# Optimization experiments

Measured on AMD Instinct MI355X. Metric: run time of the kernel, lower is better.

## Reference

```python
"""Two-layer bidirectional hybrid encoder trunk with parallel head groups.

Each layer is a pre-RMSNorm residual block modulated by a per-sequence conditioning
vector c (adaLN shift / scale / gate). One combined input projection feeds three
parallel token mixers that all read the same modulated input:
  A) LongNet-style dilated sliding-window attention with ALiBi; three (window, dilation)
     branches (128,1), (512,4), (2048,16) merged by their softmax denominators,
  B) PoolFormer-style multi-scale centred mean pooling (windows 2,4,8,16) minus identity,
     per-group linear map and per-channel scale,
  C) NATTEN-style 2-D neighbourhood attention over a (ROWS x 64) token grid with a learned
     2-D relative position bias.
Mixer outputs are concatenated over head groups and sent through one output projection,
then a conditioned SwiGLU FFN follows. A final RMSNorm closes the trunk.

Inputs: x (BATCH, SEQ, D_MODEL), c (BATCH, D_MODEL), per-layer stacked weights.
Output: (BATCH, SEQ, D_MODEL).
"""
import jax, jax.numpy as jnp
from jax import lax
import numpy as np

D_MODEL = 1024
BATCH = 8
SEQ = 4096
DEPTH = 2

HEAD_DIM = 64
N_HEADS_A = 6
N_HEADS_C = 6
WIDTH_A = N_HEADS_A * HEAD_DIM
WIDTH_C = N_HEADS_C * HEAD_DIM
WIDTH_B = D_MODEL - WIDTH_A - WIDTH_C
POOL_WINDOWS = (2, 4, 8, 16)
N_POOL_GROUPS = len(POOL_WINDOWS)
POOL_GROUP_DIM = WIDTH_B // N_POOL_GROUPS
DILATED_CONFIGS = ((128, 1), (512, 4), (2048, 16))
GRID_W = 64
NA_ROWS_MAX = 8
NA_COLS = 16
D_FF = -(-(8 * D_MODEL) // (3 * 256)) * 256
PROJ_WIDTH = 3 * WIDTH_A + WIDTH_B + 3 * WIDTH_C
EPS = 1e-6
NEG = -1e30


def rmsnorm(x, g):
    xf = x.astype(jnp.float32)
    y = xf * lax.rsqrt(jnp.mean(xf * xf, axis=-1, keepdims=True) + EPS)
    return (y * g.astype(jnp.float32)).astype(x.dtype)


def to_heads(a, n_heads):
    b, s, _ = a.shape
    return a.reshape(b, s, n_heads, HEAD_DIM).transpose(0, 2, 1, 3)


def from_heads(a):
    b, h, s, d = a.shape
    return a.transpose(0, 2, 1, 3).reshape(b, s, h * d)


def dilated_window_branch(q, k, v, slopes, window, dil):
    """Bidirectional dilated window: query t attends to t + j*dil, |j| <= window/(2*dil).
    Positions are regrouped by t mod dil so the pattern becomes a banded window of
    +-half positions inside each residue subsequence, evaluated on 3-block bands.
    Returns normalised output (B,H,S,hd) and log-sum-exp (B,H,S), both float32."""
    B, H, S, hd = q.shape
    half = window // (2 * dil)
    blk = half
    chunk = dil * blk
    L = -(-S // chunk) * chunk
    n = L // dil
    nb = n // blk

    def prep(a):
        a = jnp.pad(a, ((0, 0), (0, 0), (0, L - S), (0, 0)))
        a = a.reshape(B, H, n, dil, hd).transpose(0, 1, 3, 2, 4)
        return a.reshape(B, H, dil, nb, blk, hd)

    def band(a):
        z = jnp.zeros_like(a[:, :, :, :1])
        prev = jnp.concatenate([z, a[:, :, :, :-1]], axis=3)
        nxt = jnp.concatenate([a[:, :, :, 1:], z], axis=3)
        return jnp.concatenate([prev, a, nxt], axis=4)

    qb = prep(q)
    kn = band(prep(k))
    vn = band(prep(v))

    qi = jnp.arange(nb)[:, None] * blk + jnp.arange(blk)[None, :]
    ki = (jnp.arange(nb)[:, None] - 1) * blk + jnp.arange(3 * blk)[None, :]
    rel = ki[:, None, :] - qi[:, :, None]
    kpos = ki[None] * dil + jnp.arange(dil)[:, None, None]
    kvalid = (ki >= 0)[None] & (kpos < S)
    allowed = (jnp.abs(rel) <= half)[None] & kvalid[:, :, None, :]
    dist = (jnp.abs(rel) * dil).astype(jnp.float32)

    s = jnp.einsum('bhrnqd,bhrnkd->bhrnqk', qb, kn,
                   preferred_element_type=jnp.float32) * (hd ** -0.5)
    s = s - slopes[None, :, None, None, None, None] * dist[None, None, None]
    s = jnp.where(allowed[None, None], s, NEG)
    m = jnp.max(s, axis=-1, keepdims=True)
    p = jnp.exp(s - m)
    den = jnp.sum(p, axis=-1)
    o = jnp.einsum('bhrnqk,bhrnkd->bhrnqd', p.astype(v.dtype), vn,
                   preferred_element_type=jnp.float32) / den[..., None]
    lse = m[..., 0] + jnp.log(den)
    o = o.reshape(B, H, dil, n, hd).transpose(0, 1, 3, 2, 4).reshape(B, H, L, hd)[:, :, :S]
    lse = lse.reshape(B, H, dil, n).transpose(0, 1, 3, 2).reshape(B, H, L)[:, :, :S]
    return o, lse


def dilated_mixture_attention(q, k, v):
    """LongNet mixture of dilations: branch outputs weighted by their softmax denominators."""
    n_h = q.shape[1]
    slopes = 2.0 ** (-8.0 * (jnp.arange(n_h, dtype=jnp.float32) + 1.0) / n_h)
    outs, lses = [], []
    for window, dil in DILATED_CONFIGS:
        o, lse = dilated_window_branch(q, k, v, slopes, window, dil)
        outs.append(o)
        lses.append(lse)
    w = jax.nn.softmax(jnp.stack(lses, axis=0), axis=0)
    return jnp.sum(w[..., None] * jnp.stack(outs, axis=0), axis=0)


def neighbourhood_attention(q, k, v, rpb):
    """2-D neighbourhood attention on the (ROWS, GRID_W) grid; window min(8,ROWS) x 16,
    clamped inside the grid; key/value rows gathered per query row; rpb (H, 15, 31)."""
    B, H, S, hd = q.shape
    R = S // GRID_W
    wr = min(NA_ROWS_MAX, R)
    q = q.reshape(B, H, R, GRID_W, hd)
    k = k.reshape(B, H, R, GRID_W, hd)
    v = v.reshape(B, H, R, GRID_W, hd)
    rows = jnp.arange(R)
    rstart = jnp.clip(rows - wr // 2, 0, R - wr)
    krow = rstart[:, None] + jnp.arange(wr)[None, :]
    kg = k[:, :, krow]
    vg = v[:, :, krow]
    cols = jnp.arange(GRID_W)
    cstart = jnp.clip(cols - NA_COLS // 2, 0, GRID_W - NA_COLS)
    col_in = (cols[None, :] >= cstart[:, None]) & (cols[None, :] < cstart[:, None] + NA_COLS)
    s = jnp.einsum('bhrqd,bhrikd->bhrqik', q, kg,
                   preferred_element_type=jnp.float32) * (hd ** -0.5)
    dr = krow - rows[:, None] + (NA_ROWS_MAX - 1)
    dc = jnp.clip(cols[None, :] - cols[:, None] + NA_COLS - 1, 0, 2 * NA_COLS - 2)
    bias = rpb[:, dr[:, None, :, None], dc[None, :, None, :]]
    s = s + bias[None].astype(jnp.float32)
    s = jnp.where(col_in[:, None, :], s, NEG)
    p = jax.nn.softmax(s, axis=(-2, -1))
    o = jnp.einsum('bhrqik,bhrikd->bhrqd', p.astype(v.dtype), vg,
                   preferred_element_type=jnp.float32)
    return o.reshape(B, H, S, hd)


def multiscale_pool(u, w_pool, pool_scale):
    """Centred mean pooling (valid positions only) minus identity, per-group linear, per-channel scale.
    u: (B,S,WIDTH_B); w_pool: (G,gd,gd); pool_scale: (WIDTH_B,)."""
    B, S, _ = u.shape
    uf = u.astype(jnp.float32)
    csum = jnp.concatenate([jnp.zeros((B, 1, WIDTH_B), jnp.float32), jnp.cumsum(uf, axis=1)], axis=1)
    t = jnp.arange(S)
    outs = []
    for g, w in enumerate(POOL_WINDOWS):
        lo = jnp.clip(t - w // 2, 0, S - 1)
        hi = jnp.clip(t + w // 2 - 1, 0, S - 1)
        seg = csum[:, :, g * POOL_GROUP_DIM:(g + 1) * POOL_GROUP_DIM]
        tot = seg[:, hi + 1] - seg[:, lo]
        cnt = (hi - lo + 1).astype(jnp.float32)
        outs.append(tot / cnt[None, :, None])
    pooled = jnp.concatenate(outs, axis=-1) - uf
    pooled = pooled.reshape(B, S, N_POOL_GROUPS, POOL_GROUP_DIM)
    y = jnp.einsum('bsgc,gcd->bsgd', pooled, w_pool.astype(jnp.float32)).reshape(B, S, WIDTH_B)
    return y * pool_scale.astype(jnp.float32)


def setup_inputs(seed: int = 0) -> dict:
    key = jax.random.key(seed)
    ks = jax.random.split(key, 16)
    f32 = jnp.float32
    nrm = lambda k, shape, sc: jax.random.normal(k, shape, f32) * sc
    return {
        "x": nrm(ks[0], (BATCH, SEQ, D_MODEL), 1.0),
        "c": nrm(ks[1], (BATCH, D_MODEL), 1.0),
        "w_ada": nrm(ks[2], (DEPTH, D_MODEL, 6 * D_MODEL), D_MODEL ** -0.5),
        "b_ada": nrm(ks[3], (DEPTH, 6 * D_MODEL), 0.02),
        "norm_mix": 1.0 + nrm(ks[4], (DEPTH, D_MODEL), 0.05),
        "w_in": nrm(ks[5], (DEPTH, D_MODEL, PROJ_WIDTH), D_MODEL ** -0.5),
        "norm_a_out": 1.0 + nrm(ks[6], (DEPTH, WIDTH_A), 0.05),
        "norm_c_out": 1.0 + nrm(ks[7], (DEPTH, WIDTH_C), 0.05),
        "w_pool": nrm(ks[8], (DEPTH, N_POOL_GROUPS, POOL_GROUP_DIM, POOL_GROUP_DIM), POOL_GROUP_DIM ** -0.5),
        "pool_scale": 1.0 + nrm(ks[9], (DEPTH, WIDTH_B), 0.1),
        "rpb": nrm(ks[10], (DEPTH, N_HEADS_C, 2 * NA_ROWS_MAX - 1, 2 * NA_COLS - 1), 0.1),
        "w_out": nrm(ks[11], (DEPTH, D_MODEL, D_MODEL), D_MODEL ** -0.5),
        "norm_ffn": 1.0 + nrm(ks[12], (DEPTH, D_MODEL), 0.05),
        "w_ffn_in": nrm(ks[13], (DEPTH, D_MODEL, 2 * D_FF), D_MODEL ** -0.5),
        "w_ffn_out": nrm(ks[14], (DEPTH, D_FF, D_MODEL), D_FF ** -0.5),
        "norm_final": 1.0 + nrm(ks[15], (D_MODEL,), 0.05),
    }


def reference(x, c, w_ada, b_ada, norm_mix, w_in, norm_a_out, norm_c_out, w_pool,
              pool_scale, rpb, w_out, norm_ffn, w_ffn_in, w_ffn_out, norm_final):
    dt = x.dtype
    c_act = jax.nn.silu(c)
    splits = np.cumsum([WIDTH_A, WIDTH_A, WIDTH_A, WIDTH_B, WIDTH_C, WIDTH_C]).tolist()
    for l in range(DEPTH):
        mod = c_act @ w_ada[l] + b_ada[l]
        sh1, sc1, g1, sh2, sc2, g2 = jnp.split(mod, 6, axis=-1)

        h = rmsnorm(x, norm_mix[l]) * (1.0 + sc1[:, None]) + sh1[:, None]
        z = h @ w_in[l]
        qa, ka, va, ub, qc, kc, vc = jnp.split(z, splits, axis=-1)

        oa = dilated_mixture_attention(to_heads(qa, N_HEADS_A), to_heads(ka, N_HEADS_A),
                                       to_heads(va, N_HEADS_A))
        oa = rmsnorm(from_heads(oa), norm_a_out[l]).astype(dt)
        ob = multiscale_pool(ub, w_pool[l], pool_scale[l]).astype(dt)
        oc = neighbourhood_attention(to_heads(qc, N_HEADS_C), to_heads(kc, N_HEADS_C),
                                     to_heads(vc, N_HEADS_C), rpb[l])
        oc = rmsnorm(from_heads(oc), norm_c_out[l]).astype(dt)

        mix = jnp.concatenate([oa, ob, oc], axis=-1) @ w_out[l]
        x = x + g1[:, None] * mix

        h2 = rmsnorm(x, norm_ffn[l]) * (1.0 + sc2[:, None]) + sh2[:, None]
        gate, up = jnp.split(h2 @ w_ffn_in[l], 2, axis=-1)
        ffn = (jax.nn.silu(gate) * up) @ w_ffn_out[l]
        x = x + g2[:, None] * ffn
    return rmsnorm(x, norm_final)
```

## Files before the change

kernel.hip:

```cpp
#include <hip/hip_runtime.h>
#include <hip/hip_cooperative_groups.h>
#include <cstdio>
#include <cstdint>
namespace cg = cooperative_groups;
#ifndef MK_PER_PHASE
#define MK_PER_PHASE 0
#endif
namespace pg8 {
#define PG8_LAS __attribute__((address_space(3)))
typedef unsigned short bf16_t;
typedef short bf16x8 __attribute__((ext_vector_type(8)));
typedef float f32x4 __attribute__((ext_vector_type(4)));
typedef unsigned u32x4 __attribute__((ext_vector_type(4)));
constexpr int BM = 256, BK = 64, HALF = 128, HTB = HALF * BK * 2  , STAGE_BYTES = 8 * HTB, NXCD = 8, WGM = 8;

__host__ __device__ __forceinline__ int lds_byte(int r, int c) { const int st = (r >> 4) * 2 + (c >> 5), rr = r & 15, cc = c & 31, ob = rr * 64 + cc * 2; return st * 1024 + (ob ^ (((ob >> 9) & 1) << 5)); }
__host__ __device__ __forceinline__ void stage_rc(int b, int& R, int& C) { const int st = b / 1024, sb = b % 1024, swz = sb ^ (((sb >> 9) & 1) << 5); R = (st >> 1) * 16 + swz / 64; C = (st & 1) * 32 + (swz % 64) / 2; }
__host__ __device__ __forceinline__ int perm32(int rho) { const int n = rho >> 4, i = rho & 15; return 8 * (i >> 2) + 4 * n + (i & 3); }

struct Unit { int pm, pn; };
struct Gemm { const bf16_t* A; const bf16_t* Bt; int M, N, K; };

struct StaticOrder {
    int nM, nN, nwg, G, c;
    __host__ __device__ void init(int M, int N, int G_, int c_) { nM = M / BM; nN = N / BM; nwg = nM * nN; G = G_; c = c_; }
    __host__ __device__ bool next(int i, Unit& u) const {
        const long L = (long)i * G + c; if (L >= nwg) return false;
        int wgid = (int)L; { const int q = nwg / NXCD, r = nwg % NXCD, xcd = wgid % NXCD, off = wgid / NXCD; wgid = (xcd < r ? xcd * (q + 1) : r * (q + 1) + (xcd - r) * q) + off; }
        const int nig = WGM * nN, gid = wgid / nig, fm = gid * WGM, gsz = (nM - fm) < WGM ? (nM - fm) : WGM;
        u.pm = fm + ((wgid % nig) % gsz); u.pn = (wgid % nig) / gsz; return true;
    }
    __device__ __forceinline__ void a_ready(const Unit&) const {}
    __device__ __forceinline__ void done(const Unit&) const {}
};

__device__ __forceinline__ unsigned cvt_pk_bf16(float lo, float hi) { unsigned r; asm volatile("v_cvt_pk_bf16_f32 %0, %1, %2" : "=v"(r) : "v"(lo), "v"(hi)); return r; }
typedef float f32x2 __attribute__((ext_vector_type(2)));
typedef unsigned u32x2 __attribute__((ext_vector_type(2)));
__device__ __forceinline__ float silu_f(float g) { return g * __builtin_amdgcn_rcpf(1.0f + __builtin_amdgcn_exp2f(-1.4426950408889634f * g)); }
struct EpiZH {
    static constexpr bool PERM = true, AFTER_DRAIN = false;
    static constexpr size_t SEG = (size_t)48 * 4096 * 64;
    bf16_t* Zh;
    __device__ __forceinline__ void operator()(const f32x4 (&acc)[2][2][4][2], const Unit& u, int wr, int wc, int fr, int fq) const {
        const int m0 = u.pm * BM, b = m0 >> 12, t0 = (m0 & 4095) + wr * 64 + fr;
#pragma unroll
        for (int bj = 0; bj < 2; ++bj) {
            const int colw = u.pn * BM + bj * HALF + wc * 32;
            bf16_t* dst; int ld; float qs = 1.0f;
            if (colw >= 1152 && colw < 1408) { dst = Zh + 6 * SEG + (size_t)(b * 4096) * 256 + (colw - 1152) + 8 * fq; ld = 256; }
            else { const int cc = colw < 1152 ? colw : colw - 1408, seg = (colw < 1152 ? 0 : 3) + cc / 384, rem = cc % 384, h = rem >> 6, d0 = rem & 63;
                   dst = Zh + (size_t)seg * SEG + (size_t)(b * 6 + h) * 4096 * 64 + d0 + 8 * fq; ld = 64; qs = (seg == 0 || seg == 3) ? 0.125f * 1.4426950408889634f : 1.0f; }
#pragma unroll
            for (int ai = 0; ai < 2; ++ai)
#pragma unroll
                for (int m = 0; m < 4; ++m) { const f32x4 v0 = acc[ai][bj][m][0] * qs, v1 = acc[ai][bj][m][1] * qs;
                    u32x4 w; w.x = cvt_pk_bf16(v0[0], v0[1]); w.y = cvt_pk_bf16(v0[2], v0[3]); w.z = cvt_pk_bf16(v1[0], v1[1]); w.w = cvt_pk_bf16(v1[2], v1[3]);
                    *(u32x4*)(dst + (size_t)(t0 + ai * HALF + m * 16) * ld) = w; } }
    }
};
struct EpiSwiGLU {
    static constexpr bool PERM = true, AFTER_DRAIN = false;
    bf16_t* O; int ldc;
    __device__ __forceinline__ void operator()(const f32x4 (&acc)[2][2][4][2], const Unit& u, int wr, int wc, int fr, int fq) const {
        const int row0 = u.pm * BM + wr * 64 + fr, col0 = u.pn * HALF + wc * 32 + 8 * fq;
#pragma unroll
        for (int ai = 0; ai < 2; ++ai)
#pragma unroll
            for (int m = 0; m < 4; ++m) { bf16_t* rowp = O + (size_t)(row0 + ai * HALF + m * 16) * ldc + col0;
                const f32x4 g0 = acc[ai][0][m][0], g1 = acc[ai][0][m][1], u0 = acc[ai][1][m][0], u1 = acc[ai][1][m][1];
                u32x4 w; w.x = cvt_pk_bf16(silu_f(g0[0]) * u0[0], silu_f(g0[1]) * u0[1]); w.y = cvt_pk_bf16(silu_f(g0[2]) * u0[2], silu_f(g0[3]) * u0[3]);
                w.z = cvt_pk_bf16(silu_f(g1[0]) * u1[0], silu_f(g1[1]) * u1[1]); w.w = cvt_pk_bf16(silu_f(g1[2]) * u1[2], silu_f(g1[3]) * u1[3]);
                *(u32x4*)rowp = w; }
    }
};
template <bool BASE_F32>
struct EpiResid {
    static constexpr bool PERM = true, AFTER_DRAIN = false;
    const void* base; bf16_t* out; const float* gate;
    __device__ __forceinline__ void operator()(const f32x4 (&acc)[2][2][4][2], const Unit& u, int wr, int wc, int fr, int fq) const {
        const int row0 = u.pm * BM + wr * 64 + fr, col0 = u.pn * BM + wc * 32 + 8 * fq;
        const float* gp = gate + (size_t)(u.pm >> 4) * 6144 + col0;
        f32x4 gv[2][2];
#pragma unroll
// ... 51 lines not shown
#define PG8_WAIT_L(n) asm volatile("s_waitcnt lgkmcnt(" #n ")" ::: "memory")
#define PG8_BAR __builtin_amdgcn_s_barrier()
#define PG8_SCHED __builtin_amdgcn_sched_barrier(0)
    Unit cur, nxt; int ui = 0;
    if (!S.next(0, cur)) return;
    f32x4 acc[2][2][4][2];
#pragma unroll
    for (int a = 0; a < 2; ++a)
#pragma unroll
        for (int b = 0; b < 2; ++b)
#pragma unroll
            for (int m = 0; m < 4; ++m)
#pragma unroll
                for (int n = 0; n < 2; ++n) acc[a][b][m][n] = (f32x4){0.f, 0.f, 0.f, 0.f};
    bf16x8 At[4][2], B0[2][2], B1[2][2];
    const char* cA = (const char*)g.A + (size_t)cur.pm * tstep; const char* cB = (const char*)g.Bt + (size_t)cur.pn * tstep;
    S.a_ready(cur);
    if constexpr (SP2) {
        PG8_STAGE(PG8_SB(0, 0), cB, voffB); PG8_STAGE(PG8_SB(0, 1), cB + hstep, voffB); PG8_STAGE(PG8_SA(0, 0), cA, voffA); PG8_STAGE(PG8_SA(0, 1), cA + hstep, voffA);
        if (wr == 1) PG8_BAR;
        PG8_WAIT_V(2); PG8_BAR;
        PG8_STAGE(PG8_SB(1, 0), cB + kstep, voffB); PG8_STAGE(PG8_SA(1, 0), cA + kstep, voffA); PG8_STAGE(PG8_SB(1, 1), cB + hstep + kstep, voffB);
        PG8_WAIT_V(6); PG8_BAR;
    } else {
        PG8_STAGE(PG8_SB(0, 0), cB, voffB); PG8_STAGE(PG8_SA(0, 0), cA, voffA); PG8_STAGE(PG8_SB(0, 1), cB + hstep, voffB); PG8_STAGE(PG8_SA(0, 1), cA + hstep, voffA);
        if (wr == 1) PG8_BAR;
        PG8_WAIT_V(4); PG8_BAR;
        PG8_STAGE(PG8_SB(1, 0), cB + kstep, voffB); PG8_STAGE(PG8_SA(1, 0), cA + kstep, voffA); PG8_STAGE(PG8_SB(1, 1), cB + hstep + kstep, voffB);
        PG8_WAIT_V(6); PG8_BAR;
    }
    for (;;) {
        const bool has_next = S.next(ui + 1, nxt);
        const char* nA = has_next ? (const char*)g.A + (size_t)nxt.pm * tstep : cA; const char* nB = has_next ? (const char*)g.Bt + (size_t)nxt.pn * tstep : cB;
        for (int t = 0; t < nt; t += 2) {
            const bool last = (t == nt - 2);
            const char* a1 = cA + (size_t)(t + 1) * kstep;
            const char* a2 = last ? nA : cA + (size_t)(t + 2) * kstep; const char* b2 = last ? nB : cB + (size_t)(t + 2) * kstep;
            const char* a3 = a2 + kstep; const char* b3 = b2 + kstep;
            if (last && has_next) S.a_ready(nxt);
            if constexpr (SP2) {
            PG8_LDB(B0, 0, 0); PG8_LDB(B1, 0, 1); PG8_SCHED; PG8_LDA(At, 0, 0); PG8_STAGE(PG8_SA(1, 1), a1 + hstep, voffA);
            PG8_WAIT_V(8); PG8_WAIT_L(0); PG8_BAR; PG8_MMA(0, 0, At, B0); PG8_MMA(0, 1, At, B1); PG8_BAR; PG8_SCHED;
            PG8_LDA(At, 0, 1); PG8_STAGE(PG8_SB(0, 0), b2, voffB); PG8_STAGE(PG8_SB(0, 1), b2 + hstep, voffB); PG8_STAGE(PG8_SA(0, 0), a2, voffA);
            PG8_WAIT_V(8); PG8_WAIT_L(0); PG8_BAR; PG8_MMA(1, 0, At, B0); PG8_MMA(1, 1, At, B1); PG8_BAR; PG8_SCHED;
            PG8_LDB(B0, 1, 0); PG8_LDB(B1, 1, 1); PG8_SCHED; PG8_LDA(At, 1, 0); PG8_STAGE(PG8_SA(0, 1), a2 + hstep, voffA);
            PG8_WAIT_V(8); PG8_WAIT_L(0); PG8_BAR; PG8_MMA(0, 0, At, B0); PG8_MMA(0, 1, At, B1); PG8_BAR; PG8_SCHED;
            PG8_LDA(At, 1, 1); PG8_STAGE(PG8_SB(1, 0), b3, voffB); PG8_STAGE(PG8_SB(1, 1), b3 + hstep, voffB); PG8_STAGE(PG8_SA(1, 0), a3, voffA);
            PG8_WAIT_V(8); PG8_WAIT_L(0); PG8_BAR; PG8_MMA(1, 0, At, B0); PG8_MMA(1, 1, At, B1); PG8_BAR; PG8_SCHED;
// ... 56 lines not shown
typedef unsigned u32x4 __attribute__((ext_vector_type(4)));
typedef unsigned u32x2 __attribute__((ext_vector_type(2)));

constexpr int NWAVES = 8, NTHR = 512;
constexpr int NB = 8, SEQ = 4096, DM = 1024, MTOK = NB * SEQ, PW = 2560, FF = 2816, NLAYER = 2;
constexpr int LDS_BYTES = 163840;
constexpr int LDS_XB_OFF = 159744;
constexpr float EPS = 1e-6f, LOG2E = 1.4426950408889634f, LN2 = 0.6931471805599453f;
constexpr size_t MiB = 1u << 20;
constexpr size_t WS_MOD = 0;
constexpr size_t WS_BAR = 512 * 1024;
constexpr size_t WS_W = 1 * MiB, W_LAYER = 24 * MiB;
constexpr size_t W_IN = 0, W_OUT = 5 * MiB, W_FI = 7 * MiB, W_FO = 18 * MiB;
constexpr size_t WS_H = 49 * MiB;
constexpr size_t WS_Z = 113 * MiB;
constexpr size_t ZSEG = (size_t)48 * 4096 * 64;
constexpr size_t WS_MIX = 273 * MiB;
constexpr size_t WS_ACT = 113 * MiB;
constexpr size_t WS_OBR = 337 * MiB, OBR_STRIDE = 24 * MiB;
constexpr size_t WS_LSE = 433 * MiB;
constexpr size_t WS_X = 440 * MiB;
constexpr size_t WS_END = 504 * MiB;
static_assert(WS_ACT + (size_t)MTOK * FF * 2 <= WS_OBR && WS_Z + (size_t)MTOK * PW * 2 <= WS_MIX && W_FO + (size_t)DM * FF * 2 <= W_LAYER, "ws map");

__device__ __forceinline__ float wave_sum(float v) {
#pragma unroll
    for (int o = 1; o < 64; o <<= 1) v += __shfl_xor(v, o);
    return v;
}
__device__ __forceinline__ unsigned f2bf(float f) { unsigned u = __builtin_bit_cast(unsigned, f); return (u + 0x7fffu + ((u >> 16) & 1u)) >> 16; }
__device__ __forceinline__ unsigned pk2(float lo, float hi) { return f2bf(lo) | (f2bf(hi) << 16); }
__device__ __forceinline__ float bf_lo(unsigned w) { return __builtin_bit_cast(float, w << 16); }
__device__ __forceinline__ float bf_hi(unsigned w) { return __builtin_bit_cast(float, w & 0xffff0000u); }
#define LDS_WAIT() asm volatile("s_waitcnt lgkmcnt(0)" ::: "memory")

struct Args {
    const float *x, *c, *w_ada, *b_ada, *norm_mix, *w_in, *norm_a_out, *norm_c_out, *w_pool, *pool_scale, *rpb, *w_out, *norm_ffn, *w_ffn_in, *w_ffn_out, *norm_final;
    float* out; unsigned char* ws; int ph_lo, ph_hi;
// ... 119 lines not shown
                float y[8];
#pragma unroll
                for (int e = 0; e < 4; ++e) { const unsigned w = raw[r][j][e]; y[2 * e] = bf_lo(w) * rstd[r] * gg[2 * e]; y[2 * e + 1] = bf_hi(w) * rstd[r] * gg[2 * e + 1]; }
                if (!FINAL) {
#pragma unroll
                    for (int e = 0; e < 8; ++e) y[e] = y[e] * aa[e] + bb[e]; }
                if (FINAL) { float* o = outF + (size_t)(m + r) * DM + col; *(f32x4*)o = (f32x4){y[0], y[1], y[2], y[3]}; *(f32x4*)(o + 4) = (f32x4){y[4], y[5], y[6], y[7]}; }
                else { u32x4 w; w.x = pk2(y[0], y[1]); w.y = pk2(y[2], y[3]); w.z = pk2(y[4], y[5]); w.w = pk2(y[6], y[7]); *(u32x4*)(H + (size_t)(m + r) * DM + col) = w; } } }
#pragma unroll
        for (int r = 0; r < NR; ++r) { raw[r][0] = nxt[r][0]; raw[r][1] = nxt[r][1]; }
    }
#undef NRB_ROW
}
#define LDS_BARRIER() asm volatile("s_waitcnt lgkmcnt(0)\n\ts_barrier" ::: "memory")
__device__ __forceinline__ void pool_phase(const Args& a, int l, LAS unsigned char* lds, int tid, int vb) {
    const bf16_t* UB = (const bf16_t*)(a.ws + WS_Z) + 6 * ZSEG; bf16_t* MIX = (bf16_t*)(a.ws + WS_MIX);
    constexpr int PLP = 528, WTP = 144;
    LAS bf16_t* us = (LAS bf16_t*)lds;
    LAS unsigned char* plb = lds + 40960;
    LAS unsigned char* wt = lds + 40960 + 64 * PLP;
    static_assert(40960 + 64 * PLP + 256 * WTP <= 131072, "pool LDS map");
    const int G = gridDim.x; const bool xa = (G == 256);
    int unit = xa ? (vb & 7) * 64 + (vb >> 3) : vb; const int ustep = xa ? 32 : G, uend = xa ? (vb & 7) * 64 + 64 : 512;
    if (unit >= uend) return;
    const int c = tid & 255, g = c >> 6, th = tid >> 8, hw = 1 << g;
    const int wave = tid >> 6, lane = tid & 63, r = lane & 31, hh = lane >> 5, mg = wave & 3, mt = wave >> 2;
    { const float* wp = a.w_pool + (size_t)l * 4 * 4096;
      for (int i = tid; i < 4 * 4096; i += NTHR) { const int gg = i >> 12, cc = (i >> 6) & 63, dd = i & 63; *(LAS bf16_t*)(wt + (gg * 64 + dd) * WTP + cc * 2) = (bf16_t)f2bf(wp[i]); } }
    const float psc0 = a.pool_scale[l * 256 + mg * 64 + r], psc1 = a.pool_scale[l * 256 + mg * 64 + 32 + r];
    u32x4 pre[5];
#define POOL_LOAD(unit_) do { const int b_ = (unit_) >> 6, t0_ = ((unit_) & 63) * 64; _Pragma("unroll") for (int i_ = 0; i_ < 5; ++i_) { const int q_ = tid + NTHR * i_, rr_ = q_ >> 5, ch_ = q_ & 31, t_ = t0_ - 8 + rr_; \
        pre[i_] = (u32x4){0u, 0u, 0u, 0u}; if (t_ >= 0 && t_ < SEQ) pre[i_] = *(const u32x4*)(UB + (size_t)(b_ * SEQ + t_) * 256 + ch_ * 8); } } while (0)
    POOL_LOAD(unit);
#define US(row_) __builtin_bit_cast(float, (unsigned)us[(row_) * 256 + c] << 16)
    for (; unit < uend; unit += ustep) {
        const int b = unit >> 6, t0 = (unit & 63) * 64;
        LDS_BARRIER();
#pragma unroll
        for (int i = 0; i < 5; ++i) { const int q = tid + NTHR * i, rr = q >> 5, ch = q & 31; *(LAS u32x4*)(us + rr * 256 + ch * 8) = pre[i]; }
        LDS_BARRIER();
        if (unit + ustep < uend) POOL_LOAD(unit + ustep);
        { const int tt0 = th * 32; float s = 0.f;
          for (int q = tt0 + 8 - hw; q <= tt0 + 8 + hw - 1; ++q) s += US(q);
          for (int tt = tt0; tt < tt0 + 32; tt += 4) {
              float av[4], bv[4], cv[4], ic[4];
#pragma unroll
              for (int e = 0; e < 4; ++e) { av[e] = US(tt + e + 8 + hw); bv[e] = US(tt + e + 8 - hw); cv[e] = US(tt + e + 8);
                  const int t = t0 + tt + e; int lo = t - hw; if (lo < 0) lo = 0; int hi = t + hw - 1; if (hi > SEQ - 1) hi = SEQ - 1; ic[e] = __builtin_amdgcn_rcpf((float)(hi - lo + 1)); }
#pragma unroll
              for (int e = 0; e < 4; ++e) { *(LAS bf16_t*)(plb + (tt + e) * PLP + c * 2) = (bf16_t)f2bf(s * ic[e] - cv[e]); s += av[e] - bv[e]; } } }
        LDS_BARRIER();
        {
          const LAS unsigned char* ap = plb + (32 * mt + r) * PLP + (mg * 64 + 8 * hh) * 2;
          const LAS unsigned char* bp = wt + (mg * 64 + r) * WTP + (8 * hh) * 2;
          f32x16 y0, y1;
#pragma unroll
          for (int i = 0; i < 16; ++i) { y0[i] = 0.f; y1[i] = 0.f; }
#pragma unroll
          for (int s4 = 0; s4 < 4; ++s4) { const bf16x8 af = *(const LAS bf16x8*)(ap + 32 * s4), b0 = *(const LAS bf16x8*)(bp + 32 * s4), b1 = *(const LAS bf16x8*)(bp + 32 * WTP + 32 * s4);
              y0 = __builtin_amdgcn_mfma_f32_32x32x16_bf16(af, b0, y0, 0, 0, 0); y1 = __builtin_amdgcn_mfma_f32_32x32x16_bf16(af, b1, y1, 0, 0, 0); }
          bf16_t* op = MIX + (size_t)(b * SEQ + t0 + 32 * mt + 4 * hh) * DM + 384 + mg * 64 + r;
#pragma unroll
          for (int i = 0; i < 16; ++i) { const int tk = (i & 3) + 8 * (i >> 2); op[(size_t)tk * DM] = (bf16_t)f2bf(y0[i] * psc0); op[(size_t)tk * DM + 32] = (bf16_t)f2bf(y1[i] * psc1); } }
    }
#undef US
#undef POOL_LOAD
    __syncthreads();
}

constexpr int VP = 144;
constexpr int KT_OFF = 0, VT_OFF = 384 * VP, RPB_OFF = 2 * 384 * VP, QT_OFF = 121856;
static_assert(RPB_OFF + 6 * 15 * 31 * 4 <= QT_OFF && QT_OFF + 256 * VP <= LDS_XB_OFF, "attention LDS map");
struct PassDesc { int mode, b, h, ls, res, i0, r0, sub; };
#define D_KRLO(d_) rstart_of((d_).r0)
#define D_KRHI(d_) (rstart_of((d_).r0 + 3) + 7)
__device__ __forceinline__ int rstart_of(int r) { int s = r - 4; return s < 0 ? 0 : (s > 56 ? 56 : s); }
// ... 1 lines not shown
constexpr int NA_UNITS = 48 * 3 * 16, NC_UNITS = 48 * 16;

__device__ __forceinline__ void get_pass(int s, int nA, PassDesc& d, int vb) {
    const int x = vb & 7, li = vb >> 3, G = gridDim.x; const bool xa = (G == 256);
    d.mode = 0; d.b = 0; d.h = 0; d.ls = 0; d.res = 0; d.i0 = 0; d.r0 = 0; d.sub = 0;
    if (s < nA) { const int ia = xa ? li + 32 * s : vb + s * G, bh = (xa ? 6 * x : 0) + ia / 48, u = ia % 48, br = u >> 4, q = u & 15; d.mode = 0; d.b = bh / 6; d.h = bh % 6; d.ls = 2 * br;
        const int cpr = 16 >> d.ls;
        d.res = q / cpr; d.i0 = (q % cpr) * 256; }
    else { const int c = s - nA, ic = xa ? li + 32 * (c >> 1) : vb + (c >> 1) * G, bh = (xa ? 6 * x : 0) + ic / 16, quad = ic & 15; d.mode = 1; d.b = bh / 6; d.h = bh % 6; d.sub = c & 1; d.r0 = 4 * quad; }
}
__device__ __forceinline__ int pass_qtok(const PassDesc& d, int wave, int lane) {
    const int r = lane & 31;
    return d.mode == 0 ? (((d.i0 + 32 * wave + r) << d.ls) + d.res) : ((d.r0 + 2 * (wave >> 2) + (r >> 4)) * 64 + 16 * (wave & 3) + (r & 15));
}
__device__ __forceinline__ void attn_load_kv(const PassDesc& d, const bf16_t* Z, int tid, u32x4 (&kr)[6], u32x4 (&vr)[6]) {
    const bf16_t* Kb = Z + (size_t)(d.mode == 0 ? 1 : 4) * ZSEG + (size_t)(d.b * 6 + d.h) * SEQ * 64;
    const int n = SEQ >> d.ls;
    int tq_ = tid; asm volatile("" : "+v"(tq_));
#pragma unroll
    for (int i = 0; i < 6; ++i) { const int q = tq_ + NTHR * i, row = q >> 3, ch = q & 7; int tok;
        if (d.mode == 0) { int j = d.i0 - 64 + row; j = j < 0 ? 0 : (j > n - 1 ? n - 1 : j); tok = (j << d.ls) + d.res; }
        else { const int krhi_ = D_KRHI(d); int kr_ = D_KRLO(d) + 6 * d.sub + (row >> 6); kr_ = kr_ > krhi_ ? krhi_ : kr_; tok = kr_ * 64 + (row & 63); }
        const bf16_t* p = Kb + tok * 64 + ch * 8; kr[i] = *(const u32x4*)p; vr[i] = *(const u32x4*)(p + ZSEG); }
}
__device__ __forceinline__ void attn_load_q(const PassDesc& d, const bf16_t* Z, int wave, int lane, bf16x8 (&qf)[4]) {
    const bf16_t* qp = Z + (size_t)(d.mode == 0 ? 0 : 3) * ZSEG + ((size_t)(d.b * 6 + d.h) * SEQ + pass_qtok(d, wave, lane)) * 64 + 8 * (lane >> 5);
#pragma unroll
    for (int s = 0; s < 4; ++s) qf[s] = *(const bf16x8*)(qp + 16 * s);
}
__device__ __forceinline__ void attn_stage(LAS unsigned char* lds, int tid, const u32x4 (&kr)[6], const u32x4 (&vr)[6], const bf16x8 (&qf)[4]) {
    { const int wave_ = tid >> 6, lane_ = tid & 63; LAS unsigned char* qp_ = lds + QT_OFF + (32 * wave_ + (lane_ & 31)) * VP + 16 * (lane_ >> 5);
#pragma unroll
      for (int s_ = 0; s_ < 4; ++s_) *(LAS bf16x8*)(qp_ + 32 * s_) = qf[s_]; }
    int ts_ = tid; asm volatile("" : "+v"(ts_));
#pragma unroll
    for (int i = 0; i < 6; ++i) { const int q = ts_ + NTHR * i, row = q >> 3, ch = q & 7;
        *(LAS u32x4*)(lds + KT_OFF + row * VP + ch * 16) = kr[i]; *(LAS u32x4*)(lds + VT_OFF + row * VP + ch * 16) = vr[i]; }
}

struct AttnLane { int r, hh, n, qi, rq, cq, cstart, rs, kc0; float slope2, mid, hwid; };

// ... 118 lines not shown
        attn_stage(lds, tid, kr, vr, qc);
        LDS_BARRIER();
        if (s + 1 < npass) { get_pass(s + 1, nA, nxt, vb); attn_load_kv(nxt, Z, tid, kr, vr); attn_load_q(nxt, Z, wave, lane, qc); }
        if (cur.mode == 0 || cur.sub == 0) { m = -1e30f; lsum = 0.f;
#pragma unroll
            for (int i = 0; i < 16; ++i) { o0[i] = 0.f; o1[i] = 0.f; } }
        if (cur.mode == 0) attn_compute<0>(cur, lds, rpbl, m, lsum, o0, o1, wave, lane);
        else attn_compute<1>(cur, lds, rpbl, m, lsum, o0, o1, wave, lane);
        if (cur.mode == 0 || cur.sub == 1) attn_final(a, cur, m, lsum, o0, o1, wave, lane);
        cur = nxt;
    }
    __syncthreads();
}

__device__ __forceinline__ void phase_combine(const Args& a, int l, int lane, int gw, int NGW) {
    const bf16_t* __restrict__ OB = (const bf16_t*)(a.ws + WS_OBR); const float* __restrict__ LSE = (const float*)(a.ws + WS_LSE); bf16_t* __restrict__ MIX = (bf16_t*)(a.ws + WS_MIX);
    constexpr size_t OS = OBR_STRIDE / 2; constexpr int NT = 4;
    const bool act = lane < 48; const int ch = act ? 8 * lane : 0, hd = ch >> 6;
    float ga[8], gc[8];
    { const f32x4 a0 = *(const f32x4*)(a.norm_a_out + l * 384 + ch), a1 = *(const f32x4*)(a.norm_a_out + l * 384 + ch + 4), c0 = *(const f32x4*)(a.norm_c_out + l * 384 + ch), c1 = *(const f32x4*)(a.norm_c_out + l * 384 + ch + 4);
#pragma unroll
      for (int e = 0; e < 4; ++e) { ga[e] = a0[e]; ga[4 + e] = a1[e]; gc[e] = c0[e]; gc[4 + e] = c1[e]; } }
    for (int cj = 0; 16 * (gw + NGW * (cj >> 2)) < MTOK; ++cj) {
        const int tok0 = 16 * (gw + NGW * (cj >> 2)) + NT * (cj & 3);
        u32x4 w[NT][4]; float ls[NT][3];
#pragma unroll
        for (int t = 0; t < NT; ++t) { const size_t tok = tok0 + t;
#pragma unroll
            for (int br = 0; br < 4; ++br) w[t][br] = *(const u32x4*)(OB + br * OS + tok * 384 + ch);
#pragma unroll
            for (int br = 0; br < 3; ++br) ls[t][br] = LSE[((size_t)br * MTOK + tok) * 6 + hd]; }
#pragma unroll
        for (int t = 0; t < NT; ++t) { const size_t tok = tok0 + t;
            const float l0 = ls[t][0], l1 = ls[t][1], l2 = ls[t][2];
            const float mx = fmaxf(l0, fmaxf(l1, l2)), e0 = __expf(l0 - mx), e1 = __expf(l1 - mx), e2 = __expf(l2 - mx), inv = 1.0f / (e0 + e1 + e2);
            float va[8], vc[8]; float ssa = 0.f, ssc = 0.f;
#pragma unroll
            for (int e = 0; e < 4; ++e) { const unsigned w0 = w[t][0][e], w1 = w[t][1][e], w2 = w[t][2][e], w3 = w[t][3][e];
                va[2 * e] = (e0 * bf_lo(w0) + e1 * bf_lo(w1) + e2 * bf_lo(w2)) * inv; va[2 * e + 1] = (e0 * bf_hi(w0) + e1 * bf_hi(w1) + e2 * bf_hi(w2)) * inv;
                vc[2 * e] = bf_lo(w3); vc[2 * e + 1] = bf_hi(w3);
                ssa += va[2 * e] * va[2 * e] + va[2 * e + 1] * va[2 * e + 1]; ssc += vc[2 * e] * vc[2 * e] + vc[2 * e + 1] * vc[2 * e + 1]; }
            if (!act) { ssa = 0.f; ssc = 0.f; }
            const float ra = 1.0f / sqrtf(wave_sum(ssa) * (1.0f / 384.0f) + EPS), rc = 1.0f / sqrtf(wave_sum(ssc) * (1.0f / 384.0f) + EPS);
            if (act) { u32x4 oa, oc;
#pragma unroll
                for (int e = 0; e < 4; ++e) { oa[e] = pk2(va[2 * e] * ra * ga[2 * e], va[2 * e + 1] * ra * ga[2 * e + 1]); oc[e] = pk2(vc[2 * e] * rc * gc[2 * e], vc[2 * e + 1] * rc * gc[2 * e + 1]); }
                *(u32x4*)(MIX + tok * DM + ch) = oa; *(u32x4*)(MIX + tok * DM + 640 + ch) = oc; } }
    }
}

#define XB_TMO      128
#define XB_XCNT(j)  (256  + 64 * (j))
#define XB_XSUB(j)  (1280 + 64 * (j))
#define XB_XGEN(j)  (2304 + 64 * (j))
#define XB_TOP      3328
#define XB_TOPGEN   3392
#define XCD_BAR_WORDS 3456
#define XB_SPIN_CAP (1u << 18)

__device__ __forceinline__ unsigned xb_ld(unsigned* p)              { return __hip_atomic_load(p, __ATOMIC_RELAXED, __HIP_MEMORY_SCOPE_AGENT); }
__device__ __forceinline__ unsigned xb_add(unsigned* p, unsigned v) { return __hip_atomic_fetch_add(p, v, __ATOMIC_RELAXED, __HIP_MEMORY_SCOPE_AGENT); }
__device__ __forceinline__ unsigned xb_xcc_id() { return (unsigned)__builtin_amdgcn_s_getreg((3 << 11) | 20) & 0xFu; }
// ... 94 lines not shown
    for (int it = 0; it < n_it; ++it) {
        const int ph = a.ph_lo + (REPM ? (it >> 1) : it);
        if (REPM && (it & 1) && !((ph >= 1 && ph < N_PHASES - 1 && ((REPM >> ((ph - 1) & 7)) & 1u)) || (ph == 0 && (REPM & 0x100u)))) continue;
        const bool dummy = REPM && (it & 1);
        if (it == 1) xcd_barrier(xbar);
        const bool regular = it >= 1 && __builtin_amdgcn_readfirstlane((int)xst[3]) != 0;
        if (it > 1) { if (regular) xcd_barrier_local(xbar); else xcd_barrier(xbar); }
        const int vb = regular ? __builtin_amdgcn_readfirstlane((int)(xst[2] * 8u + xbar.x)) : (int)blockIdx.x;
        int tid = threadIdx.x; asm volatile("" : "+v"(tid));
        const int lane = tid & 63, wave = __builtin_amdgcn_readfirstlane(tid >> 6);
        const int NGW = gridDim.x * NWAVES, gw = (gridDim.x == 256) ? 256 * (vb & 7) + 8 * (vb >> 3) + wave : vb * NWAVES + wave;
        if (ph == 0) { if (PHM & 1) phase_p0(a, lds, tid, lane, wave); continue; }
        if (ph == N_PHASES - 1) { if (PHM & 2) norm_rows_bf<true>((const bf16_t*)(a.ws + WS_X), a.norm_final, nullptr, nullptr, nullptr, a.out, gw, NGW, lane); continue; }
        const int l = (ph - 1) >> 3, k = (ph - 1) & 7;
        const float* modl = (const float*)(a.ws + WS_MOD) + (size_t)l * NB * 6144;
        bf16_t* H = (bf16_t*)(a.ws + WS_H); bf16_t* Z = (bf16_t*)(a.ws + WS_Z); bf16_t* MIX = (bf16_t*)(a.ws + WS_MIX); bf16_t* ACT = (bf16_t*)(a.ws + WS_ACT);
        const unsigned char* wl = a.ws + WS_W + (size_t)l * W_LAYER;
        bf16_t* XS = (bf16_t*)(a.ws + WS_X);
        if (k == 0) { if (PHM & 4) { if (l == 0) norm_rows<false>(a.x, a.norm_mix + l * DM, modl + 1024, modl, H, nullptr, gw, NGW, lane);
                                         else norm_rows_bf<false>(XS, a.norm_mix + l * DM, modl + 1024, modl, H, nullptr, gw, NGW, lane); } }
        else if (k == 1) { if (PHM & 8) { pg8::Gemm g{H, (const bf16_t*)(wl + W_IN), MTOK, PW, DM}; pg8::StaticOrder S; S.init(MTOK, PW, gridDim.x, vb);
            pg8::EpiZH E{Z}; pg8::gemm_phase<pg8::EpiZH, pg8::StaticOrder, true, true>(lds, g, S, E, tid); } }
        else if (k == 2) { if (PHM & 16) phase_mix(a, l, lds, tid, lane, wave, vb); }
        else if (k == 3) { if (PHM & 32) phase_combine(a, l, lane, gw, NGW); }
        else if (k == 4) { if (PHM & 64) { pg8::Gemm g{MIX, (const bf16_t*)(wl + W_OUT), MTOK, DM, DM}; pg8::StaticOrder S; S.init(MTOK, DM, gridDim.x, vb);
            if (l == 0) { pg8::EpiResid<true> E{a.x, dummy ? (bf16_t*)(a.ws + 337 * MiB) : XS, modl + 2048}; pg8::gemm_phase<pg8::EpiResid<true>, pg8::StaticOrder, true, true>(lds, g, S, E, tid); }
            else { pg8::EpiResid<false> E{XS, XS, modl + 2048}; pg8::gemm_phase<pg8::EpiResid<false>, pg8::StaticOrder, true, true>(lds, g, S, E, tid); } } }
        else if (k == 5) { if (PHM & 128) norm_rows_bf<false>(XS, a.norm_ffn + l * DM, modl + 4096, modl + 3072, H, nullptr, gw, NGW, lane); }
        else if (k == 6) { if (PHM & 256) { pg8::Gemm g{H, (const bf16_t*)(wl + W_FI), MTOK, 2 * FF, DM}; pg8::StaticOrder S; S.init(MTOK, 2 * FF, gridDim.x, vb);
            pg8::EpiSwiGLU E{ACT, FF}; pg8::gemm_phase<pg8::EpiSwiGLU, pg8::StaticOrder, true, true>(lds, g, S, E, tid); } }
        else { if (PHM & 512) { pg8::Gemm g{ACT, (const bf16_t*)(wl + W_FO), MTOK, DM, FF}; pg8::StaticOrder S; S.init(MTOK, DM, gridDim.x, vb);
            pg8::EpiResid<false> E{XS, dummy ? (bf16_t*)(a.ws + 337 * MiB) : XS, modl + 5120}; pg8::gemm_phase<pg8::EpiResid<false>, pg8::StaticOrder, true, true>(lds, g, S, E, tid); } }
    }
}

extern "C" void kernel_launch(void* const* d_in, const int* in_sizes, int n_in, void* d_out, int out_size, void* d_ws, size_t ws_size, hipStream_t stream) {
    static int grid = 0;
    if (grid == 0) {
        if (n_in != 16 || out_size != MTOK * DM || ws_size < WS_END) { fprintf(stderr, "kernel_launch: unexpected shapes (n_in %d out %d ws %zu)\n", n_in, out_size, ws_size); grid = -1; return; }
        int dev = 0, cus = 0, per_cu = 0;
        hipGetDevice(&dev); hipDeviceGetAttribute(&cus, hipDeviceAttributeMultiprocessorCount, dev);
        if (hipFuncSetAttribute((const void*)fwd_mega, hipFuncAttributeMaxDynamicSharedMemorySize, LDS_BYTES) != hipSuccess) { fprintf(stderr, "kernel_launch: hipFuncSetAttribute failed\n"); grid = -1; return; }
        if (hipOccupancyMaxActiveBlocksPerMultiprocessor(&per_cu, (const void*)fwd_mega, NTHR, LDS_BYTES) != hipSuccess || per_cu < 1) { fprintf(stderr, "kernel_launch: occupancy query says %d\n", per_cu); per_cu = 1; }
        (void)hipGetLastError();
        grid = cus * (per_cu > 1 ? 1 : per_cu);
    }
// ... 18 lines not shown
```

Before: 1.938 ms.

## Regroup Z, MIX and ACT workspace buffers into per-batch contiguous blocks

```diff
diff --git a/kernel.hip b/kernel.hip
--- a/kernel.hip
+++ b/kernel.hip
@@ -19,7 +19,7 @@
 __host__ __device__ __forceinline__ int perm32(int rho) { const int n = rho >> 4, i = rho & 15; return 8 * (i >> 2) + 4 * n + (i & 3); }
 
 struct Unit { int pm, pn; };
-struct Gemm { const bf16_t* A; const bf16_t* Bt; int M, N, K; };
+struct Gemm { const bf16_t* A; const bf16_t* Bt; int M, N, K; size_t agap; };
 
 struct StaticOrder {
     int nM, nN, nwg, G, c;
@@ -40,7 +40,7 @@
 __device__ __forceinline__ float silu_f(float g) { return g * __builtin_amdgcn_rcpf(1.0f + __builtin_amdgcn_exp2f(-1.4426950408889634f * g)); }
 struct EpiZH {
     static constexpr bool PERM = true, AFTER_DRAIN = false;
-    static constexpr size_t SEG = (size_t)48 * 4096 * 64;
+    static constexpr size_t SEG = (size_t)6 * 4096 * 64, BLK = (size_t)14 << 20;
     bf16_t* Zh;
     __device__ __forceinline__ void operator()(const f32x4 (&acc)[2][2][4][2], const Unit& u, int wr, int wc, int fr, int fq) const {
         const int m0 = u.pm * BM, b = m0 >> 12, t0 = (m0 & 4095) + wr * 64 + fr;
@@ -48,9 +48,9 @@
         for (int bj = 0; bj < 2; ++bj) {
             const int colw = u.pn * BM + bj * HALF + wc * 32;
             bf16_t* dst; int ld; float qs = 1.0f;
-            if (colw >= 1152 && colw < 1408) { dst = Zh + 6 * SEG + (size_t)(b * 4096) * 256 + (colw - 1152) + 8 * fq; ld = 256; }
+            if (colw >= 1152 && colw < 1408) { dst = Zh + (size_t)b * BLK + 6 * SEG + (colw - 1152) + 8 * fq; ld = 256; }
             else { const int cc = colw < 1152 ? colw : colw - 1408, seg = (colw < 1152 ? 0 : 3) + cc / 384, rem = cc % 384, h = rem >> 6, d0 = rem & 63;
-                   dst = Zh + (size_t)seg * SEG + (size_t)(b * 6 + h) * 4096 * 64 + d0 + 8 * fq; ld = 64; qs = (seg == 0 || seg == 3) ? 0.125f * 1.4426950408889634f : 1.0f; }
+                   dst = Zh + (size_t)b * BLK + (size_t)seg * SEG + (size_t)h * 4096 * 64 + d0 + 8 * fq; ld = 64; qs = (seg == 0 || seg == 3) ? 0.125f * 1.4426950408889634f : 1.0f; }
 #pragma unroll
             for (int ai = 0; ai < 2; ++ai)
 #pragma unroll
@@ -61,13 +61,13 @@
 };
 struct EpiSwiGLU {
     static constexpr bool PERM = true, AFTER_DRAIN = false;
-    bf16_t* O; int ldc;
+    bf16_t* O; int ldc; size_t ogap;
     __device__ __forceinline__ void operator()(const f32x4 (&acc)[2][2][4][2], const Unit& u, int wr, int wc, int fr, int fq) const {
         const int row0 = u.pm * BM + wr * 64 + fr, col0 = u.pn * HALF + wc * 32 + 8 * fq;
 #pragma unroll
         for (int ai = 0; ai < 2; ++ai)
 #pragma unroll
-            for (int m = 0; m < 4; ++m) { bf16_t* rowp = O + (size_t)(row0 + ai * HALF + m * 16) * ldc + col0;
+            for (int m = 0; m < 4; ++m) { bf16_t* rowp = O + (size_t)(row0 + ai * HALF + m * 16) * ldc + (size_t)(u.pm >> 4) * ogap + col0;
                 const f32x4 g0 = acc[ai][0][m][0], g1 = acc[ai][0][m][1], u0 = acc[ai][1][m][0], u1 = acc[ai][1][m][1];
                 u32x4 w; w.x = cvt_pk_bf16(silu_f(g0[0]) * u0[0], silu_f(g0[1]) * u0[1]); w.y = cvt_pk_bf16(silu_f(g0[2]) * u0[2], silu_f(g0[3]) * u0[3]);
                 w.z = cvt_pk_bf16(silu_f(g1[0]) * u1[0], silu_f(g1[1]) * u1[1]); w.w = cvt_pk_bf16(silu_f(g1[2]) * u1[2], silu_f(g1[3]) * u1[3]);
@@ -149,7 +149,7 @@
 #pragma unroll
                 for (int n = 0; n < 2; ++n) acc[a][b][m][n] = (f32x4){0.f, 0.f, 0.f, 0.f};
     bf16x8 At[4][2], B0[2][2], B1[2][2];
-    const char* cA = (const char*)g.A + (size_t)cur.pm * tstep; const char* cB = (const char*)g.Bt + (size_t)cur.pn * tstep;
+    const char* cA = (const char*)g.A + (size_t)cur.pm * tstep + (size_t)(cur.pm >> 4) * g.agap * 2; const char* cB = (const char*)g.Bt + (size_t)cur.pn * tstep;
     S.a_ready(cur);
     if constexpr (SP2) {
         PG8_STAGE(PG8_SB(0, 0), cB, voffB); PG8_STAGE(PG8_SB(0, 1), cB + hstep, voffB); PG8_STAGE(PG8_SA(0, 0), cA, voffA); PG8_STAGE(PG8_SA(0, 1), cA + hstep, voffA);
@@ -166,7 +166,7 @@
     }
     for (;;) {
         const bool has_next = S.next(ui + 1, nxt);
-        const char* nA = has_next ? (const char*)g.A + (size_t)nxt.pm * tstep : cA; const char* nB = has_next ? (const char*)g.Bt + (size_t)nxt.pn * tstep : cB;
+        const char* nA = has_next ? (const char*)g.A + (size_t)nxt.pm * tstep + (size_t)(nxt.pm >> 4) * g.agap * 2 : cA; const char* nB = has_next ? (const char*)g.Bt + (size_t)nxt.pn * tstep : cB;
         for (int t = 0; t < nt; t += 2) {
             const bool last = (t == nt - 2);
             const char* a1 = cA + (size_t)(t + 1) * kstep;
@@ -253,14 +253,17 @@
 constexpr size_t W_IN = 0, W_OUT = 5 * MiB, W_FI = 7 * MiB, W_FO = 18 * MiB;
 constexpr size_t WS_H = 49 * MiB;
 constexpr size_t WS_Z = 113 * MiB;
-constexpr size_t ZSEG = (size_t)48 * 4096 * 64;
-constexpr size_t WS_MIX = 273 * MiB;
-constexpr size_t WS_ACT = 113 * MiB;
+constexpr size_t BLK_E = (size_t)14 * MiB;
+constexpr size_t ZSEG = (size_t)6 * 4096 * 64;
+constexpr size_t UB_OFF_E = 6 * ZSEG;
+constexpr size_t MIX_OFF_E = (size_t)10 * MiB;
+constexpr size_t MIX_GAP_E = BLK_E - (size_t)4096 * 1024;
+constexpr size_t ACT_GAP_E = BLK_E - (size_t)4096 * 2816;
 constexpr size_t WS_OBR = 337 * MiB, OBR_STRIDE = 24 * MiB;
 constexpr size_t WS_LSE = 433 * MiB;
 constexpr size_t WS_X = 440 * MiB;
 constexpr size_t WS_END = 504 * MiB;
-static_assert(WS_ACT + (size_t)MTOK * FF * 2 <= WS_OBR && WS_Z + (size_t)MTOK * PW * 2 <= WS_MIX && W_FO + (size_t)DM * FF * 2 <= W_LAYER, "ws map");
+static_assert(WS_Z + 8 * BLK_E * 2 <= WS_OBR && UB_OFF_E + (size_t)4096 * 256 <= MIX_OFF_E && MIX_OFF_E + (size_t)4096 * 1024 <= BLK_E && (size_t)4096 * 2816 <= BLK_E && W_FO + (size_t)DM * FF * 2 <= W_LAYER, "ws map");
 
 __device__ __forceinline__ float wave_sum(float v) {
 #pragma unroll
@@ -410,7 +413,7 @@
 }
 #define LDS_BARRIER() asm volatile("s_waitcnt lgkmcnt(0)\n\ts_barrier" ::: "memory")
 __device__ __forceinline__ void pool_phase(const Args& a, int l, LAS unsigned char* lds, int tid, int vb) {
-    const bf16_t* UB = (const bf16_t*)(a.ws + WS_Z) + 6 * ZSEG; bf16_t* MIX = (bf16_t*)(a.ws + WS_MIX);
+    const bf16_t* UB = (const bf16_t*)(a.ws + WS_Z) + UB_OFF_E; bf16_t* MIX = (bf16_t*)(a.ws + WS_Z) + MIX_OFF_E;
     constexpr int PLP = 528, WTP = 144;
     LAS bf16_t* us = (LAS bf16_t*)lds;
     LAS unsigned char* plb = lds + 40960;
@@ -426,7 +429,7 @@
     const float psc0 = a.pool_scale[l * 256 + mg * 64 + r], psc1 = a.pool_scale[l * 256 + mg * 64 + 32 + r];
     u32x4 pre[5];
 #define POOL_LOAD(unit_) do { const int b_ = (unit_) >> 6, t0_ = ((unit_) & 63) * 64; _Pragma("unroll") for (int i_ = 0; i_ < 5; ++i_) { const int q_ = tid + NTHR * i_, rr_ = q_ >> 5, ch_ = q_ & 31, t_ = t0_ - 8 + rr_; \
-        pre[i_] = (u32x4){0u, 0u, 0u, 0u}; if (t_ >= 0 && t_ < SEQ) pre[i_] = *(const u32x4*)(UB + (size_t)(b_ * SEQ + t_) * 256 + ch_ * 8); } } while (0)
+        pre[i_] = (u32x4){0u, 0u, 0u, 0u}; if (t_ >= 0 && t_ < SEQ) pre[i_] = *(const u32x4*)(UB + (size_t)b_ * BLK_E + (size_t)t_ * 256 + ch_ * 8); } } while (0)
     POOL_LOAD(unit);
 #define US(row_) __builtin_bit_cast(float, (unsigned)us[(row_) * 256 + c] << 16)
     for (; unit < uend; unit += ustep) {
@@ -455,7 +458,7 @@
 #pragma unroll
           for (int s4 = 0; s4 < 4; ++s4) { const bf16x8 af = *(const LAS bf16x8*)(ap + 32 * s4), b0 = *(const LAS bf16x8*)(bp + 32 * s4), b1 = *(const LAS bf16x8*)(bp + 32 * WTP + 32 * s4);
               y0 = __builtin_amdgcn_mfma_f32_32x32x16_bf16(af, b0, y0, 0, 0, 0); y1 = __builtin_amdgcn_mfma_f32_32x32x16_bf16(af, b1, y1, 0, 0, 0); }
-          bf16_t* op = MIX + (size_t)(b * SEQ + t0 + 32 * mt + 4 * hh) * DM + 384 + mg * 64 + r;
+          bf16_t* op = MIX + (size_t)b * BLK_E + (size_t)(t0 + 32 * mt + 4 * hh) * DM + 384 + mg * 64 + r;
 #pragma unroll
           for (int i = 0; i < 16; ++i) { const int tk = (i & 3) + 8 * (i >> 2); op[(size_t)tk * DM] = (bf16_t)f2bf(y0[i] * psc0); op[(size_t)tk * DM + 32] = (bf16_t)f2bf(y1[i] * psc1); } }
     }
@@ -487,7 +490,7 @@
     return d.mode == 0 ? (((d.i0 + 32 * wave + r) << d.ls) + d.res) : ((d.r0 + 2 * (wave >> 2) + (r >> 4)) * 64 + 16 * (wave & 3) + (r & 15));
 }
 __device__ __forceinline__ void attn_load_kv(const PassDesc& d, const bf16_t* Z, int tid, u32x4 (&kr)[6], u32x4 (&vr)[6]) {
-    const bf16_t* Kb = Z + (size_t)(d.mode == 0 ? 1 : 4) * ZSEG + (size_t)(d.b * 6 + d.h) * SEQ * 64;
+    const bf16_t* Kb = Z + (size_t)d.b * BLK_E + (size_t)(d.mode == 0 ? 1 : 4) * ZSEG + (size_t)d.h * SEQ * 64;
     const int n = SEQ >> d.ls;
     int tq_ = tid; asm volatile("" : "+v"(tq_));
 #pragma unroll
@@ -497,7 +500,7 @@
         const bf16_t* p = Kb + tok * 64 + ch * 8; kr[i] = *(const u32x4*)p; vr[i] = *(const u32x4*)(p + ZSEG); }
 }
 __device__ __forceinline__ void attn_load_q(const PassDesc& d, const bf16_t* Z, int wave, int lane, bf16x8 (&qf)[4]) {
-    const bf16_t* qp = Z + (size_t)(d.mode == 0 ? 0 : 3) * ZSEG + ((size_t)(d.b * 6 + d.h) * SEQ + pass_qtok(d, wave, lane)) * 64 + 8 * (lane >> 5);
+    const bf16_t* qp = Z + (size_t)d.b * BLK_E + (size_t)(d.mode == 0 ? 0 : 3) * ZSEG + ((size_t)d.h * SEQ + pass_qtok(d, wave, lane)) * 64 + 8 * (lane >> 5);
 #pragma unroll
     for (int s = 0; s < 4; ++s) qf[s] = *(const bf16x8*)(qp + 16 * s);
 }
@@ -646,7 +649,7 @@
 }
 
 __device__ __forceinline__ void phase_combine(const Args& a, int l, int lane, int gw, int NGW) {
-    const bf16_t* __restrict__ OB = (const bf16_t*)(a.ws + WS_OBR); const float* __restrict__ LSE = (const float*)(a.ws + WS_LSE); bf16_t* __restrict__ MIX = (bf16_t*)(a.ws + WS_MIX);
+    const bf16_t* __restrict__ OB = (const bf16_t*)(a.ws + WS_OBR); const float* __restrict__ LSE = (const float*)(a.ws + WS_LSE); bf16_t* __restrict__ MIX = (bf16_t*)(a.ws + WS_Z) + MIX_OFF_E;
     constexpr size_t OS = OBR_STRIDE / 2; constexpr int NT = 4;
     const bool act = lane < 48; const int ch = act ? 8 * lane : 0, hd = ch >> 6;
     float ga[8], gc[8];
@@ -677,7 +680,7 @@
             if (act) { u32x4 oa, oc;
 #pragma unroll
                 for (int e = 0; e < 4; ++e) { oa[e] = pk2(va[2 * e] * ra * ga[2 * e], va[2 * e + 1] * ra * ga[2 * e + 1]); oc[e] = pk2(vc[2 * e] * rc * gc[2 * e], vc[2 * e + 1] * rc * gc[2 * e + 1]); }
-                *(u32x4*)(MIX + tok * DM + ch) = oa; *(u32x4*)(MIX + tok * DM + 640 + ch) = oc; } }
+                bf16_t* mp = MIX + (tok >> 12) * BLK_E + (tok & 4095) * DM + ch; *(u32x4*)mp = oa; *(u32x4*)(mp + 640) = oc; } }
     }
 }
 
@@ -802,22 +805,22 @@
         if (ph == N_PHASES - 1) { if (PHM & 2) norm_rows_bf<true>((const bf16_t*)(a.ws + WS_X), a.norm_final, nullptr, nullptr, nullptr, a.out, gw, NGW, lane); continue; }
         const int l = (ph - 1) >> 3, k = (ph - 1) & 7;
         const float* modl = (const float*)(a.ws + WS_MOD) + (size_t)l * NB * 6144;
-        bf16_t* H = (bf16_t*)(a.ws + WS_H); bf16_t* Z = (bf16_t*)(a.ws + WS_Z); bf16_t* MIX = (bf16_t*)(a.ws + WS_MIX); bf16_t* ACT = (bf16_t*)(a.ws + WS_ACT);
+        bf16_t* H = (bf16_t*)(a.ws + WS_H); bf16_t* Z = (bf16_t*)(a.ws + WS_Z); bf16_t* MIX = (bf16_t*)(a.ws + WS_Z) + MIX_OFF_E; bf16_t* ACT = (bf16_t*)(a.ws + WS_Z);
         const unsigned char* wl = a.ws + WS_W + (size_t)l * W_LAYER;
         bf16_t* XS = (bf16_t*)(a.ws + WS_X);
         if (k == 0) { if (PHM & 4) { if (l == 0) norm_rows<false>(a.x, a.norm_mix + l * DM, modl + 1024, modl, H, nullptr, gw, NGW, lane);
                                          else norm_rows_bf<false>(XS, a.norm_mix + l * DM, modl + 1024, modl, H, nullptr, gw, NGW, lane); } }
-        else if (k == 1) { if (PHM & 8) { pg8::Gemm g{H, (const bf16_t*)(wl + W_IN), MTOK, PW, DM}; pg8::StaticOrder S; S.init(MTOK, PW, gridDim.x, vb);
+        else if (k == 1) { if (PHM & 8) { pg8::Gemm g{H, (const bf16_t*)(wl + W_IN), MTOK, PW, DM, 0}; pg8::StaticOrder S; S.init(MTOK, PW, gridDim.x, vb);
             pg8::EpiZH E{Z}; pg8::gemm_phase<pg8::EpiZH, pg8::StaticOrder, true, true>(lds, g, S, E, tid); } }
         else if (k == 2) { if (PHM & 16) phase_mix(a, l, lds, tid, lane, wave, vb); }
         else if (k == 3) { if (PHM & 32) phase_combine(a, l, lane, gw, NGW); }
-        else if (k == 4) { if (PHM & 64) { pg8::Gemm g{MIX, (const bf16_t*)(wl + W_OUT), MTOK, DM, DM}; pg8::StaticOrder S; S.init(MTOK, DM, gridDim.x, vb);
+        else if (k == 4) { if (PHM & 64) { pg8::Gemm g{MIX, (const bf16_t*)(wl + W_OUT), MTOK, DM, DM, MIX_GAP_E}; pg8::StaticOrder S; S.init(MTOK, DM, gridDim.x, vb);
             if (l == 0) { pg8::EpiResid<true> E{a.x, dummy ? (bf16_t*)(a.ws + 337 * MiB) : XS, modl + 2048}; pg8::gemm_phase<pg8::EpiResid<true>, pg8::StaticOrder, true, true>(lds, g, S, E, tid); }
             else { pg8::EpiResid<false> E{XS, XS, modl + 2048}; pg8::gemm_phase<pg8::EpiResid<false>, pg8::StaticOrder, true, true>(lds, g, S, E, tid); } } }
         else if (k == 5) { if (PHM & 128) norm_rows_bf<false>(XS, a.norm_ffn + l * DM, modl + 4096, modl + 3072, H, nullptr, gw, NGW, lane); }
-        else if (k == 6) { if (PHM & 256) { pg8::Gemm g{H, (const bf16_t*)(wl + W_FI), MTOK, 2 * FF, DM}; pg8::StaticOrder S; S.init(MTOK, 2 * FF, gridDim.x, vb);
-            pg8::EpiSwiGLU E{ACT, FF}; pg8::gemm_phase<pg8::EpiSwiGLU, pg8::StaticOrder, true, true>(lds, g, S, E, tid); } }
-        else { if (PHM & 512) { pg8::Gemm g{ACT, (const bf16_t*)(wl + W_FO), MTOK, DM, FF}; pg8::StaticOrder S; S.init(MTOK, DM, gridDim.x, vb);
+        else if (k == 6) { if (PHM & 256) { pg8::Gemm g{H, (const bf16_t*)(wl + W_FI), MTOK, 2 * FF, DM, 0}; pg8::StaticOrder S; S.init(MTOK, 2 * FF, gridDim.x, vb);
+            pg8::EpiSwiGLU E{ACT, FF, ACT_GAP_E}; pg8::gemm_phase<pg8::EpiSwiGLU, pg8::StaticOrder, true, true>(lds, g, S, E, tid); } }
+        else { if (PHM & 512) { pg8::Gemm g{ACT, (const bf16_t*)(wl + W_FO), MTOK, DM, FF, ACT_GAP_E}; pg8::StaticOrder S; S.init(MTOK, DM, gridDim.x, vb);
             pg8::EpiResid<false> E{XS, dummy ? (bf16_t*)(a.ws + 337 * MiB) : XS, modl + 5120}; pg8::gemm_phase<pg8::EpiResid<false>, pg8::StaticOrder, true, true>(lds, g, S, E, tid); } }
     }
 }
```

After: 1.936 ms (median of 2 runs). No clear change (-0.1%).
